# Kernel optimization log

Measured on AMD Instinct MI355X. Metric: run time of the kernel, lower is better.

Reference implementation:

```python
"""One inference step of a 1-layer hybrid streaming encoder (parallel head groups, Hymba-style).

Per layer: adaLN(c)-modulated RMSNorm -> ONE combined input projection whose columns are split between
  * forgetting-attention heads (FoX): q, k, v (8 heads x 64) and 8 per-head forget-gate logits
  * a short gated convolution group (LFM2 style): gates B, C and input u (512 channels = 8 groups x 64)
Each group's output is RMS-normalised, the two are concatenated and mapped by ONE output projection,
then an adaLN-gated residual add; then an adaLN-modulated squared-ReLU MLP; final adaLN RMSNorm.

Inputs:
  x_prompt (BATCH, SEQ, D_MODEL), x_sample (DEC_BATCH, DEC_SEQ, D_MODEL)
  cache_k, cache_v (DEPTH, DEC_BATCH, PAST_LEN, N_ATT_HEADS, HEAD_DIM)
  cache_logf       (DEPTH, DEC_BATCH, PAST_LEN, N_ATT_HEADS)   per-row log forget values
  cache_conv       (DEPTH, DEC_BATCH, CONV_WIDTH-1, CONV_DIM)  last conv input rows
  c_prompt (BATCH, D_MODEL), c_sample (DEC_BATCH, D_MODEL)      conditioning vectors
  weights (leading DEPTH axis for per-layer arrays)
Returns the tuple:
  (y_prompt (BATCH, SEQ, D_MODEL), y_sample (DEC_BATCH, DEC_SEQ, D_MODEL),
   new_k_prompt (DEPTH, BATCH, SEQ, H, HD), new_v_prompt (DEPTH, BATCH, SEQ, H, HD),
   new_logf_prompt (DEPTH, BATCH, SEQ, H), new_conv_prompt (DEPTH, BATCH, CONV_WIDTH-1, CONV_DIM),
   new_k_sample (DEPTH, DEC_BATCH, DEC_SEQ, H, HD), new_v_sample (DEPTH, DEC_BATCH, DEC_SEQ, H, HD),
   new_logf_sample (DEPTH, DEC_BATCH, DEC_SEQ, H), new_conv_sample (DEPTH, DEC_BATCH, CONV_WIDTH-1, CONV_DIM))
"""
import jax, jax.numpy as jnp
from jax import lax

D_MODEL = 1024
BATCH = 16
SEQ = 4096
DEPTH = 1
DEC_BATCH = 8
DEC_SEQ = 16
PAST_LEN = 4096

N_ATT_HEADS = 8
HEAD_DIM = 64
ATT_DIM = N_ATT_HEADS * HEAD_DIM
N_CONV_GROUPS = 8
CONV_DIM = N_CONV_GROUPS * HEAD_DIM
CONV_WIDTH = 3
D_FF = 4 * D_MODEL
Q_BLOCK = 128
NORM_EPS = 1e-6
PROJ_DIM = 3 * ATT_DIM + N_ATT_HEADS + 3 * CONV_DIM
ATT_SCALE = HEAD_DIM ** -0.5


def rmsnorm(x, g):
    xf = x.astype(jnp.float32)
    y = xf * lax.rsqrt(jnp.mean(xf * xf, axis=-1, keepdims=True) + NORM_EPS)
    return (y * g.astype(jnp.float32)).astype(x.dtype)


def modulate(h, shift, scale):
    return h * (1 + scale[:, None, :]) + shift[:, None, :]


def to_heads(t):
    return t.reshape(t.shape[:-1] + (N_ATT_HEADS, HEAD_DIM))


def mix_inputs(h, w_in, b_f):
    p = h @ w_in
    cuts = [ATT_DIM, 2 * ATT_DIM, 3 * ATT_DIM, 3 * ATT_DIM + N_ATT_HEADS,
            3 * ATT_DIM + N_ATT_HEADS + CONV_DIM, 3 * ATT_DIM + N_ATT_HEADS + 2 * CONV_DIM]
    q, k, v, fl, bg, cg, u = jnp.split(p, cuts, axis=-1)
    logf = jax.nn.log_sigmoid(fl.astype(jnp.float32) + b_f.astype(jnp.float32))
    return to_heads(q), to_heads(k), to_heads(v), logf, bg, cg * u


def fox_prompt(q, k, v, logf):
    B, S = q.shape[0], q.shape[1]
    nb = S // Q_BLOCK
    F = jnp.cumsum(logf, axis=1)
    Fk = F.transpose(0, 2, 1)[:, :, None, :]
    qb = q.reshape(B, nb, Q_BLOCK, N_ATT_HEADS, HEAD_DIM).transpose(1, 0, 2, 3, 4)
    Fqb = F.reshape(B, nb, Q_BLOCK, N_ATT_HEADS).transpose(1, 0, 3, 2)
    kpos = jnp.arange(S)

    def block(args):
        qi, fqi, bi = args
        s = jnp.einsum('bqhd,bkhd->bhqk', qi, k, preferred_element_type=jnp.float32) * ATT_SCALE
        s = s + fqi[..., None] - Fk
        qpos = bi * Q_BLOCK + jnp.arange(Q_BLOCK)
        s = jnp.where(kpos[None, :] <= qpos[:, None], s, -jnp.inf)
        p = jax.nn.softmax(s, axis=-1)
        return jnp.einsum('bhqk,bkhd->bqhd', p.astype(v.dtype), v)

    o = lax.map(block, (qb, Fqb, jnp.arange(nb)))
    return o.transpose(1, 0, 2, 3, 4).reshape(B, S, ATT_DIM)


def fox_sample(q, k, v, logf, ck, cv, clogf):
    B, T = q.shape[0], q.shape[1]
    P = ck.shape[1]
    k_all = jnp.concatenate([ck.astype(k.dtype), k], axis=1)
    v_all = jnp.concatenate([cv.astype(v.dtype), v], axis=1)
    F = jnp.cumsum(jnp.concatenate([clogf.astype(jnp.float32), logf], axis=1), axis=1)
    Fq = F[:, P:].transpose(0, 2, 1)[..., None]
    Fk = F.transpose(0, 2, 1)[:, :, None, :]
    s = jnp.einsum('bqhd,bkhd->bhqk', q, k_all, preferred_element_type=jnp.float32) * ATT_SCALE
    s = s + Fq - Fk
    mask = jnp.arange(P + T)[None, :] <= (P + jnp.arange(T))[:, None]
    s = jnp.where(mask, s, -jnp.inf)
    p = jax.nn.softmax(s, axis=-1)
    o = jnp.einsum('bhqk,bkhd->bqhd', p.astype(v_all.dtype), v_all)
    return o.reshape(B, T, ATT_DIM)


def short_conv(u, prev, w_conv):
    ue = jnp.concatenate([prev.astype(u.dtype), u], axis=1)
    y = lax.conv_general_dilated(ue, w_conv[:, None, :].astype(u.dtype), window_strides=(1,),
                                 padding='VALID', dimension_numbers=('NWC', 'WIO', 'NWC'),
                                 feature_group_count=CONV_DIM)
    return y, ue[:, -(CONV_WIDTH - 1):]


def run_layer(x, c, w_ada, b_ada, g1, g2, w_in, b_f, w_conv, g_att, g_conv, w_out, w_up, w_down,
              attend, conv_prev):
    sh1, sc1, gt1, sh2, sc2, gt2 = jnp.split(jax.nn.silu(c) @ w_ada + b_ada, 6, axis=-1)
    h = modulate(rmsnorm(x, g1), sh1, sc1)
    q, k, v, logf, bg, u = mix_inputs(h, w_in, b_f)
    att = attend(q, k, v, logf)
    cv, conv_state = short_conv(u, conv_prev, w_conv)
    merged = jnp.concatenate([rmsnorm(att, g_att), rmsnorm(bg * cv, g_conv)], axis=-1)
    x = x + gt1[:, None, :] * (merged @ w_out)
    h = modulate(rmsnorm(x, g2), sh2, sc2)
    x = x + gt2[:, None, :] * (jnp.square(jax.nn.relu(h @ w_up)) @ w_down)
    return x, k, v, logf, conv_state


def setup_inputs(seed: int = 0) -> dict:
    key = jax.random.key(seed)
    ks = jax.random.split(key, 24)

    def nrm(k, shape, scale=1.0):
        return jax.random.normal(k, shape, jnp.float32) * scale

    return {
        'x_prompt': nrm(ks[0], (BATCH, SEQ, D_MODEL)),
        'x_sample': nrm(ks[1], (DEC_BATCH, DEC_SEQ, D_MODEL)),
        'cache_k': nrm(ks[2], (DEPTH, DEC_BATCH, PAST_LEN, N_ATT_HEADS, HEAD_DIM)),
        'cache_v': nrm(ks[3], (DEPTH, DEC_BATCH, PAST_LEN, N_ATT_HEADS, HEAD_DIM)),
        'cache_logf': jax.nn.log_sigmoid(3.0 + nrm(ks[4], (DEPTH, DEC_BATCH, PAST_LEN, N_ATT_HEADS))),
        'cache_conv': nrm(ks[5], (DEPTH, DEC_BATCH, CONV_WIDTH - 1, CONV_DIM), 0.5),
        'c_prompt': nrm(ks[6], (BATCH, D_MODEL)),
        'c_sample': nrm(ks[7], (DEC_BATCH, D_MODEL)),
        'w_ada': nrm(ks[8], (DEPTH, D_MODEL, 6 * D_MODEL), 0.2 * D_MODEL ** -0.5),
        'b_ada': nrm(ks[9], (DEPTH, 6 * D_MODEL), 0.01),
        'g_norm1': 1.0 + nrm(ks[10], (DEPTH, D_MODEL), 0.05),
        'g_norm2': 1.0 + nrm(ks[11], (DEPTH, D_MODEL), 0.05),
        'w_in': nrm(ks[12], (DEPTH, D_MODEL, PROJ_DIM), D_MODEL ** -0.5),
        'b_f': 3.0 + nrm(ks[13], (DEPTH, N_ATT_HEADS), 0.5),
        'w_conv': nrm(ks[14], (DEPTH, CONV_WIDTH, CONV_DIM), CONV_WIDTH ** -0.5),
        'g_attn_out': 1.0 + nrm(ks[15], (DEPTH, ATT_DIM), 0.05),
        'g_conv_out': 1.0 + nrm(ks[16], (DEPTH, CONV_DIM), 0.05),
        'w_out': nrm(ks[17], (DEPTH, D_MODEL, D_MODEL), D_MODEL ** -0.5),
        'w_up': nrm(ks[18], (DEPTH, D_MODEL, D_FF), D_MODEL ** -0.5),
        'w_down': nrm(ks[19], (DEPTH, D_FF, D_MODEL), D_FF ** -0.5),
        'w_ada_final': nrm(ks[20], (D_MODEL, 2 * D_MODEL), 0.2 * D_MODEL ** -0.5),
        'b_ada_final': nrm(ks[21], (2 * D_MODEL,), 0.01),
        'g_final': 1.0 + nrm(ks[22], (D_MODEL,), 0.05),
    }


def reference(x_prompt, x_sample, cache_k, cache_v, cache_logf, cache_conv, c_prompt, c_sample,
              w_ada, b_ada, g_norm1, g_norm2, w_in, b_f, w_conv, g_attn_out, g_conv_out, w_out,
              w_up, w_down, w_ada_final, b_ada_final, g_final):
    xp, xs = x_prompt, x_sample
    kp, vp, lp, cp = [], [], [], []
    ksl, vsl, lsl, csl = [], [], [], []
    for l in range(DEPTH):
        lw = (w_ada[l], b_ada[l], g_norm1[l], g_norm2[l], w_in[l], b_f[l], w_conv[l],
              g_attn_out[l], g_conv_out[l], w_out[l], w_up[l], w_down[l])
        prev0 = jnp.zeros((xp.shape[0], CONV_WIDTH - 1, CONV_DIM), xp.dtype)
        xp, k1, v1, f1, s1 = run_layer(xp, c_prompt, *lw, fox_prompt, prev0)
        ck, cv, cf = cache_k[l], cache_v[l], cache_logf[l]
        attend_s = lambda q, k, v, f, ck=ck, cv=cv, cf=cf: fox_sample(q, k, v, f, ck, cv, cf)
        xs, k2, v2, f2, s2 = run_layer(xs, c_sample, *lw, attend_s, cache_conv[l])
        kp.append(k1); vp.append(v1); lp.append(f1); cp.append(s1)
        ksl.append(k2); vsl.append(v2); lsl.append(f2); csl.append(s2)

    def final(x, c):
        sh, sc = jnp.split(jax.nn.silu(c) @ w_ada_final + b_ada_final, 2, axis=-1)
        return modulate(rmsnorm(x, g_final), sh, sc)

    y_prompt = final(xp, c_prompt)
    y_sample = final(xs, c_sample)
    return (y_prompt, y_sample,
            jnp.stack(kp), jnp.stack(vp), jnp.stack(lp), jnp.stack(cp),
            jnp.stack(ksl), jnp.stack(vsl), jnp.stack(lsl), jnp.stack(csl))
```

## Files before the change

kernel.hip:

```cpp
#include <hip/hip_runtime.h>
#include <hip/hip_cooperative_groups.h>
#include <cstdio>
#include <cstdint>
#include <cmath>
namespace cg = cooperative_groups;

constexpr int MP = 65536;
constexpr int MS = 128;
constexpr int MPAD = 65792;
constexpr int DMODEL = 1024, FFD = 4096, NIN = 3072, PROJ = 3080;
constexpr float NORM_EPS = 1e-6f;
constexpr float LOG2E = 1.4426950408889634f;
constexpr float QSCALE = 0.125f * 1.4426950408889634f;
constexpr size_t O_YP = 0, O_YS = 67108864, O_KP = 67239936, O_VP = 100794368, O_LP = 134348800, O_CP = 134873088,
                 O_KS = 134889472, O_VS = 134955008, O_LS = 135020544, O_CS = 135021568;
constexpr size_t MiB = 1u << 20;
constexpr size_t WS_WIN = 0, WS_WOUT = 6 * MiB, WS_WUP = 8 * MiB, WS_WDN = 16 * MiB;
constexpr size_t WS_MOD = 24 * MiB, WS_MODF = 24 * MiB + 640 * 1024, WS_GM2 = 24 * MiB + 896 * 1024, WS_BU = 25 * MiB;
constexpr size_t WS_SST = 25 * MiB + 512 * 1024;
constexpr size_t WS_FS = 26 * MiB, WS_FSS = 28 * MiB, WS_PART = 30 * MiB, WS_SS = 32 * MiB;
constexpr size_t WS_R1 = 40 * MiB;
constexpr size_t R1_XN = WS_R1, R1_Q = WS_R1 + (size_t)MPAD * 2048;
constexpr size_t BUF512 = (size_t)MPAD * 512;
constexpr size_t WS_X1 = WS_R1 + 514 * MiB;
// ... 202 lines not shown
        if (wr == 1) PG8_BAR;
        PG8_WAIT_V(4); PG8_BAR;
        PG8_STAGE(PG8_SB(1, 0), cB + kstep, voffB); PG8_STAGE(PG8_SA(1, 0), cA + kstep, voffA); PG8_STAGE(PG8_SB(1, 1), cB + hstep + kstep, voffB);
        PG8_WAIT_V(6); PG8_BAR;
    }
    for (;;) {
        const bool has_next = S.next(ui + 1, nxt);
        const char* nA = has_next ? (const char*)g.A + (size_t)nxt.pm * tstep : cA; const char* nB = has_next ? (const char*)g.Bt + (size_t)nxt.pn * tstep : cB;
        for (int t = 0; t < nt; t += 2) {
            const bool last = (t == nt - 2);
            const char* a1 = cA + (size_t)(t + 1) * kstep;
            const char* a2 = last ? nA : cA + (size_t)(t + 2) * kstep; const char* b2 = last ? nB : cB + (size_t)(t + 2) * kstep;
            const char* a3 = a2 + kstep; const char* b3 = b2 + kstep;
            if (last && has_next) S.a_ready(nxt);
            if constexpr (SP2) {
            PG8_LDB(B0, 0, 0); PG8_LDB(B1, 0, 1); PG8_SCHED; PG8_LDA(At, 0, 0); PG8_STAGE(PG8_SA(1, 1), a1 + hstep, voffA);
            PG8_WAIT_V(8); PG8_WAIT_L(0); PG8_BAR; PG8_MMA(0, 0, At, B0); PG8_MMA(0, 1, At, B1); PG8_BAR; PG8_SCHED;
            PG8_LDA(At, 0, 1); PG8_STAGE(PG8_SB(0, 0), b2, voffB); PG8_STAGE(PG8_SB(0, 1), b2 + hstep, voffB); PG8_STAGE(PG8_SA(0, 0), a2, voffA);
            PG8_WAIT_V(8); PG8_WAIT_L(0); PG8_BAR; PG8_MMA(1, 0, At, B0); PG8_MMA(1, 1, At, B1); PG8_BAR; PG8_SCHED;
            PG8_LDB(B0, 1, 0); PG8_LDB(B1, 1, 1); PG8_SCHED; PG8_LDA(At, 1, 0); PG8_STAGE(PG8_SA(0, 1), a2 + hstep, voffA);
            PG8_WAIT_V(8); PG8_WAIT_L(0); PG8_BAR; PG8_MMA(0, 0, At, B0); PG8_MMA(0, 1, At, B1); PG8_BAR; PG8_SCHED;
            PG8_LDA(At, 1, 1); PG8_STAGE(PG8_SB(1, 0), b3, voffB); PG8_STAGE(PG8_SB(1, 1), b3 + hstep, voffB); PG8_STAGE(PG8_SA(1, 0), a3, voffA);
            PG8_WAIT_V(8); PG8_WAIT_L(0); PG8_BAR; PG8_MMA(1, 0, At, B0); PG8_MMA(1, 1, At, B1); PG8_BAR; PG8_SCHED;
            } else {
            PG8_LDB(B0, 0, 0); PG8_SCHED; PG8_LDA(At, 0, 0); PG8_STAGE(PG8_SA(1, 1), a1 + hstep, voffA);
            PG8_WAIT_L(8); PG8_BAR; PG8_WAIT_L(0); PG8_MMA(0, 0, At, B0); PG8_BAR; PG8_SCHED;
            PG8_LDB(B1, 0, 1); PG8_STAGE(PG8_SB(0, 0), b2, voffB);
            PG8_BAR; PG8_WAIT_L(0); PG8_MMA(0, 1, At, B1); PG8_BAR;
            PG8_LDA(At, 0, 1); PG8_STAGE(PG8_SA(0, 0), a2, voffA);
            PG8_BAR; PG8_WAIT_L(0); PG8_MMA(1, 0, At, B0); PG8_BAR; PG8_SCHED;
            PG8_STAGE(PG8_SB(0, 1), b2 + hstep, voffB);
            PG8_WAIT_V(6); PG8_BAR; PG8_MMA(1, 1, At, B1); PG8_BAR;
            PG8_LDB(B0, 1, 0); PG8_SCHED; PG8_LDA(At, 1, 0); PG8_STAGE(PG8_SA(0, 1), a2 + hstep, voffA);
            PG8_WAIT_L(8); PG8_BAR; PG8_WAIT_L(0); PG8_MMA(0, 0, At, B0); PG8_BAR; PG8_SCHED;
            PG8_LDB(B1, 1, 1); PG8_STAGE(PG8_SB(1, 0), b3, voffB);
            PG8_BAR; PG8_WAIT_L(0); PG8_MMA(0, 1, At, B1); PG8_BAR;
            PG8_LDA(At, 1, 1); PG8_STAGE(PG8_SA(1, 0), a3, voffA);
            PG8_BAR; PG8_WAIT_L(0); PG8_MMA(1, 0, At, B0); PG8_BAR; PG8_SCHED;
            PG8_STAGE(PG8_SB(1, 1), b3 + hstep, voffB);
            PG8_WAIT_V(6); PG8_BAR; PG8_MMA(1, 1, At, B1); PG8_BAR;
            }
        }
        if constexpr (ALIGN_EPI) { if (wr == 0) PG8_BAR; }
        if constexpr (!Epi::AFTER_DRAIN) { E(acc, cur, wr, wc, fr, fq); S.done(cur); }
        if (!has_next) break;
#pragma unroll
        for (int a = 0; a < 2; ++a)
#pragma unroll
            for (int b = 0; b < 2; ++b)
#pragma unroll
                for (int m = 0; m < 4; ++m)
#pragma unroll
                    for (int n = 0; n < 2; ++n) acc[a][b][m][n] = (f32x4){0.f, 0.f, 0.f, 0.f};
        cur = nxt; cA = nA; cB = nB; ++ui;
        if constexpr (ALIGN_EPI) { if (wr == 1) PG8_BAR; }
    }
    PG8_WAIT_V(0);
    if constexpr (!ALIGN_EPI) { if (wr == 0) PG8_BAR; }
    PG8_BAR;
    if constexpr (Epi::AFTER_DRAIN) { E.fused(acc, cur, wr, wc, fr, fq, lds, wid, lane); S.done(cur); }
#undef PG8_SA
#undef PG8_SB
#undef PG8_STAGE
#undef PG8_LDA
#undef PG8_LDB
#undef PG8_MMA
#undef PG8_WAIT_V
#undef PG8_WAIT_L
#undef PG8_BAR
#undef PG8_SCHED
}
}

#define LAS __attribute__((address_space(3)))
typedef unsigned short bf16;
typedef float f32x4 __attribute__((ext_vector_type(4)));
typedef unsigned u32x4 __attribute__((ext_vector_type(4)));
typedef unsigned u32x2 __attribute__((ext_vector_type(2)));
typedef short bf16x8 __attribute__((ext_vector_type(8)));
typedef short s16x4 __attribute__((ext_vector_type(4)));
typedef float f32x16 __attribute__((ext_vector_type(16)));
#define LDS_WAIT() asm volatile("s_waitcnt lgkmcnt(0)" ::: "memory")
__device__ __forceinline__ float wave_sum(float v) {
#pragma unroll
    for (int o = 1; o < 64; o <<= 1) v += __shfl_xor(v, o);
    return v;
}
__device__ __forceinline__ float wave_max(float v) {
#pragma unroll
    for (int o = 1; o < 64; o <<= 1) v = fmaxf(v, __shfl_xor(v, o));
    return v;
}
__device__ __forceinline__ float bf2f(unsigned b) { return __uint_as_float(b << 16); }
__device__ __forceinline__ unsigned f2bf(float f) { unsigned u = __float_as_uint(f); return (u + 0x7fffu + ((u >> 16) & 1u)) >> 16; }
__device__ __forceinline__ unsigned pk2(float lo, float hi) { return pg8::cvt_pk_bf16(lo, hi); }
__device__ __forceinline__ void unpack8(const u32x4 w, float (&v)[8]) {
    v[0] = bf2f(w.x & 0xffffu); v[1] = __uint_as_float(w.x & 0xffff0000u); v[2] = bf2f(w.y & 0xffffu); v[3] = __uint_as_float(w.y & 0xffff0000u);
    v[4] = bf2f(w.z & 0xffffu); v[5] = __uint_as_float(w.z & 0xffff0000u); v[6] = bf2f(w.w & 0xffffu); v[7] = __uint_as_float(w.w & 0xffff0000u);
}
__device__ __forceinline__ u32x4 pack8f(const float (&v)[8]) { u32x4 w; w.x = pk2(v[0], v[1]); w.y = pk2(v[2], v[3]); w.z = pk2(v[4], v[5]); w.w = pk2(v[6], v[7]); return w; }

struct Args { const float* in[23]; float* out; unsigned char* ws; };
enum { I_XP = 0, I_XS, I_CK, I_CV, I_CLF, I_CCONV, I_CP, I_CS, I_WADA, I_BADA, I_G1, I_G2, I_WIN, I_BF, I_WCONV, I_GATT, I_GCONV, I_WOUT, I_WUP, I_WDN, I_WADAF, I_BADAF, I_GF };

constexpr int NWAVES = 8, NTHR = 512;
constexpr int RING_BYTES = 131072, LDS_BYTES = 147456;

__device__ __forceinline__ void gemv24_group(const LAS float* A, LAS float* red, const float* W, int pitch, int col0, const float* bias, float* out, int opitch, int tid) {
    const int c = tid & 31, kg = tid >> 5;
    float acc[24];
#pragma unroll
    for (int r = 0; r < 24; ++r) acc[r] = 0.f;
    const float* wp = W + (size_t)(kg * 64) * pitch + col0 + c;
    const LAS float* ap = A + kg * 64;
#pragma unroll 2
    for (int k4 = 0; k4 < 16; ++k4) {
        const float w0 = wp[0], w1 = wp[pitch], w2 = wp[2 * (size_t)pitch], w3 = wp[3 * (size_t)pitch]; wp += 4 * (size_t)pitch;
#pragma unroll
        for (int r = 0; r < 24; ++r) { const f32x4 a = *(const LAS f32x4*)(ap + r * 1024 + k4 * 4); acc[r] += (a[0] * w0 + a[1] * w1) + (a[2] * w2 + a[3] * w3); }
    }
#pragma unroll
    for (int r = 0; r < 24; ++r) acc[r] += __shfl_xor(acc[r], 32);
    const int wid = tid >> 6, lane = tid & 63;
    if (lane < 32) {
#pragma unroll
        for (int r = 0; r < 24; ++r) red[(wid * 24 + r) * 32 + c] = acc[r];
    }
    __syncthreads();
    for (int o = tid; o < 768; o += NTHR) {
        const int r = o >> 5, cc = o & 31; float s = 0.f;
#pragma unroll
        for (int w = 0; w < 8; ++w) s += red[(w * 24 + r) * 32 + cc];
        if (bias) s += bias[col0 + cc];
        out[(size_t)r * opitch + col0 + cc] = s;
    }
    __syncthreads();
}

__device__ __forceinline__ void transpose_item(const float* W, int pitch, int K, bf16* WT, int k0, int nsrc0, int ndst0, LAS float* scr, int lane) {
#pragma unroll 8
    for (int i = 0; i < 32; ++i) { const int kk = 2 * i + (lane >> 5); scr[kk * 33 + (lane & 31)] = W[(size_t)(k0 + kk) * pitch + nsrc0 + (lane & 31)]; }
    LDS_WAIT(); asm volatile("" ::: "memory");
    const int c = lane & 7;
#pragma unroll
    for (int j = 0; j < 4; ++j) { const int n = (lane >> 3) + 8 * j; const LAS float* s = scr + (8 * c) * 33 + n;
        u32x4 o; o.x = pk2(s[0 * 33], s[1 * 33]); o.y = pk2(s[2 * 33], s[3 * 33]); o.z = pk2(s[4 * 33], s[5 * 33]); o.w = pk2(s[6 * 33], s[7 * 33]);
        *(u32x4*)(WT + (size_t)(ndst0 + n) * K + k0 + 8 * c) = o; }
    LDS_WAIT(); asm volatile("" ::: "memory");
}

namespace att {
constexpr int SEQ = 4096, D = 64, DM = 512, QB = 256, QBLK = 32, KVBLK = 64, NW = 8;
constexpr int SLOTB = 8192;
constexpr int LDS_K = 0, LDS_V = 2 * SLOTB, LDS_WS = 4 * SLOTB, LDS_OST = LDS_WS + 2048, LDS_F = LDS_OST + NW * 4096, LDS_END = LDS_F + 16384;
static_assert(LDS_END <= RING_BYTES, "attention LDS");
__device__ __forceinline__ int crow(int r, int hi) { return (r & 3) + 8 * (r >> 2) + 4 * hi; }
__device__ __forceinline__ void cmask(f32x16& p0, f32x16& p1, int jb, int qrel, int hi) {
    const float NEG = -INFINITY; const int kb = 64 * jb + 4 * hi;
#pragma unroll
    for (int r = 0; r < 16; ++r) { const int kv = kb + (r & 3) + 8 * (r >> 2); if (kv > qrel) p0[r] = NEG; if (kv + 32 > qrel) p1[r] = NEG; }
}
__device__ __forceinline__ void glds16(const void* gsrc, unsigned lds_dst) { unsigned keep;
    asm volatile("s_mov_b32 %0, m0\n\ts_mov_b32 m0, %2\n\ts_nop 0\n\tglobal_load_lds_dwordx4 %1, off\n\ts_mov_b32 m0, %0" : "=&s"(keep) : "v"(gsrc), "s"(lds_dst) : "memory"); }
__device__ __forceinline__ float max3f(float a, float b, float c) { return fmaxf(fmaxf(a, b), c); }
__device__ __forceinline__ float rowmax(const f32x16& p0, const f32x16& p1) {
    float a = max3f(p0[0], p0[1], p1[0]), b = max3f(p0[2], p0[3], p1[1]); a = max3f(a, p1[2], p1[3]);
#pragma unroll
    for (int r = 4; r < 16; r += 4) { a = max3f(a, p0[r], p0[r + 1]); b = max3f(b, p0[r + 2], p0[r + 3]); a = max3f(a, p1[r], p1[r + 1]); b = max3f(b, p1[r + 2], p1[r + 3]); }
    const float m = fmaxf(a, b);
    auto rr = __builtin_amdgcn_permlane32_swap(__float_as_uint(m), __float_as_uint(m), false, false);
    return fmaxf(__uint_as_float(rr[0]), __uint_as_float(rr[1]));
}
#define ATT_WAIT_BAR0() asm volatile("s_waitcnt vmcnt(0) lgkmcnt(0)\n\ts_barrier" ::: "memory")
__device__ __forceinline__ void qkt(f32x16& p0, f32x16& p1, const LAS char* Kslot, const bf16x8* qr, const f32x16& cin, int r32, int hi) {
    const LAS char* kb = Kslot + hi * 1024 + r32 * 16;
#pragma unroll
    for (int d0 = 0; d0 < 4; ++d0) {
        const bf16x8 b0 = *(const LAS bf16x8*)(kb + d0 * 2048);
        const bf16x8 b1 = *(const LAS bf16x8*)(kb + d0 * 2048 + 512);
        if (d0 == 0) { p0 = __builtin_amdgcn_mfma_f32_32x32x16_bf16(b0, qr[0], cin, 0, 0, 0); p1 = __builtin_amdgcn_mfma_f32_32x32x16_bf16(b1, qr[0], cin, 0, 0, 0); }
        else { p0 = __builtin_amdgcn_mfma_f32_32x32x16_bf16(b0, qr[d0], p0, 0, 0, 0); p1 = __builtin_amdgcn_mfma_f32_32x32x16_bf16(b1, qr[d0], p1, 0, 0, 0); }
    }
}
__device__ __forceinline__ void pv(f32x16* o, int vb, bf16x8 pa0, bf16x8 pa1, bf16x8 pa2, bf16x8 pa3) {
    s16x4 lo[2][4], hi[2][4];
#pragma unroll
    for (int d0 = 0; d0 < 2; ++d0)
#pragma unroll
        for (int ks = 0; ks < 4; ++ks) {
            asm volatile("ds_read_b64_tr_b16 %0,%1 offset:%c2" : "=&v"(lo[d0][ks]) : "v"(vb), "i"(d0 * 4096 + ks * 1024) : "memory");
            asm volatile("ds_read_b64_tr_b16 %0,%1 offset:%c2" : "=&v"(hi[d0][ks]) : "v"(vb), "i"(d0 * 4096 + ks * 1024 + 512) : "memory"); }
    asm volatile("s_waitcnt lgkmcnt(0)" ::: "memory"); __builtin_amdgcn_sched_barrier(0);
#define ATT_PK(d, k) (bf16x8){lo[d][k][0], lo[d][k][1], lo[d][k][2], lo[d][k][3], hi[d][k][0], hi[d][k][1], hi[d][k][2], hi[d][k][3]}
    o[0] = __builtin_amdgcn_mfma_f32_32x32x16_bf16(pa0, ATT_PK(0, 0), o[0], 0, 0, 0);
    o[1] = __builtin_amdgcn_mfma_f32_32x32x16_bf16(pa0, ATT_PK(1, 0), o[1], 0, 0, 0);
    o[0] = __builtin_amdgcn_mfma_f32_32x32x16_bf16(pa1, ATT_PK(0, 1), o[0], 0, 0, 0);
    o[1] = __builtin_amdgcn_mfma_f32_32x32x16_bf16(pa1, ATT_PK(1, 1), o[1], 0, 0, 0);
    o[0] = __builtin_amdgcn_mfma_f32_32x32x16_bf16(pa2, ATT_PK(0, 2), o[0], 0, 0, 0);
    o[1] = __builtin_amdgcn_mfma_f32_32x32x16_bf16(pa2, ATT_PK(1, 2), o[1], 0, 0, 0);
    o[0] = __builtin_amdgcn_mfma_f32_32x32x16_bf16(pa3, ATT_PK(0, 3), o[0], 0, 0, 0);
    o[1] = __builtin_amdgcn_mfma_f32_32x32x16_bf16(pa3, ATT_PK(1, 3), o[1], 0, 0, 0);
#undef ATT_PK
}
__device__ __forceinline__ void attn_unit(int b, int h, int qb, const bf16* Q, const bf16* __restrict__ K, const bf16* __restrict__ V, bf16* O, const float* __restrict__ F2g, LAS char* shm) {
    int tid_ = threadIdx.x; asm volatile("" : "+v"(tid_));
    const int tid = tid_, lane = tid & 63, r32 = lane & 31, hi = lane >> 5; const int wid = __builtin_amdgcn_readfirstlane(tid >> 6);
    const long rowbase = (long)b * SEQ; const int q0 = qb * QB;
    const bf16* Qw = Q + (rowbase + q0 + wid * QBLK) * DM + h * D;
    const bf16* Kh = K + rowbase * DM + h * D, *Vh = V + rowbase * DM + h * D;
    const unsigned lds0 = (unsigned)(uintptr_t)shm;
    LAS float* wsf = (LAS float*)(shm + LDS_WS) + wid * 64;
    LAS float* Fl = (LAS float*)(shm + LDS_F);
    const bf16* ksrc = Kh + (long)lane * DM + wid * 8;
    const bf16* vsrc = Vh + (long)(16 * (wid & 3) + (lane >> 2)) * DM + (wid >> 2) * 32 + (lane & 3) * 8;
    const unsigned kdst = lds0 + LDS_K + wid * 1024, vdst = lds0 + LDS_V + wid * 1024;
#define DMA_K(t, slot) glds16(ksrc + (long)(t) * KVBLK * DM, (unsigned)__builtin_amdgcn_readfirstlane(kdst + (slot)))
#define DMA_V(t, slot) glds16(vsrc + (long)(t) * KVBLK * DM, (unsigned)__builtin_amdgcn_readfirstlane(vdst + (slot)))
    const int vb0 = (int)(lds0 + LDS_V) + ((lane >> 4) & 1) * 32 + (lane & 3) * 8 + (4 * hi + ((lane & 15) >> 2)) * 64;
    const int NT = (q0 + QB) / KVBLK;
    DMA_K(0, 0); DMA_V(0, 0);
    for (int i = tid; i < NT * 64; i += NTHR) Fl[i] = F2g[i];
    bf16x8 qr[4];
#pragma unroll
    for (int d0 = 0; d0 < 4; ++d0) qr[d0] = *reinterpret_cast<const bf16x8*>(&Qw[(long)r32 * DM + d0 * 16 + hi * 8]);
    const float fqv = F2g[q0 + wid * QBLK + r32];
    f32x16 cin;
#pragma unroll
    for (int r = 0; r < 16; ++r) cin[r] = fqv;
    float mref = 0.f, l_reg = 0.f; f32x16 o[2];
#pragma unroll
    for (int r = 0; r < 16; ++r) { o[0][r] = 0.f; o[1][r] = 0.f; }
    const int qrel = wid * QBLK + r32;
    for (int t = 0; t < NT; ++t) {
        const int slot = (t & 1) * SLOTB;
        ATT_WAIT_BAR0();
        if (t + 1 < NT) { DMA_K(t + 1, slot ^ SLOTB); DMA_V(t + 1, slot ^ SLOTB); }
        const int jb = t - (NT - 4);
        if (jb >= 0 && 64 * jb > wid * QBLK + 31) continue;
        f32x16 p0, p1;
        qkt(p0, p1, (const LAS char*)(shm + LDS_K + slot), qr, cin, r32, hi);
#pragma unroll
        for (int g = 0; g < 4; ++g) {
            const f32x4 f0 = *(const LAS f32x4*)(Fl + 64 * t + 8 * g + 4 * hi), f1 = *(const LAS f32x4*)(Fl + 64 * t + 32 + 8 * g + 4 * hi);
#pragma unroll
            for (int j = 0; j < 4; ++j) { p0[4 * g + j] -= f0[j]; p1[4 * g + j] -= f1[j]; }
        }
        if (jb >= 0) cmask(p0, p1, jb, qrel, hi);
        const float rm = rowmax(p0, p1);
        bool resc = false;
        if (t == 0 || __any(rm > 8.0f)) {
            const float dl = (t == 0) ? rm : fmaxf(rm, 0.f);
            mref += dl;
#pragma unroll
            for (int r = 0; r < 16; ++r) { p0[r] -= dl; p1[r] -= dl; }
#pragma unroll
            for (int r = 0; r < 16; ++r) cin[r] = fqv - mref;
            if (t != 0) { const float f = __builtin_amdgcn_exp2f(-dl); l_reg *= f; if (hi == 0) wsf[r32] = f; resc = true; }
        }
        float sacc = 0.f;
#pragma unroll
        for (int r = 0; r < 16; ++r) { p0[r] = __builtin_amdgcn_exp2f(p0[r]); p1[r] = __builtin_amdgcn_exp2f(p1[r]); sacc += p0[r] + p1[r]; }
        l_reg += sacc;
        u32x4 pw0, pw1, pw2, pw3;
        pw0 = (u32x4){pk2(p0[0], p0[1]), pk2(p0[2], p0[3]), pk2(p0[4], p0[5]), pk2(p0[6], p0[7])};
        pw1 = (u32x4){pk2(p0[8], p0[9]), pk2(p0[10], p0[11]), pk2(p0[12], p0[13]), pk2(p0[14], p0[15])};
        pw2 = (u32x4){pk2(p1[0], p1[1]), pk2(p1[2], p1[3]), pk2(p1[4], p1[5]), pk2(p1[6], p1[7])};
        pw3 = (u32x4){pk2(p1[8], p1[9]), pk2(p1[10], p1[11]), pk2(p1[12], p1[13]), pk2(p1[14], p1[15])};
        if (resc) {
            LDS_WAIT();
#pragma unroll
            for (int r = 0; r < 16; ++r) { const float f = wsf[crow(r, hi)]; o[0][r] *= f; o[1][r] *= f; }
        }
        pv(o, vb0 + slot, __builtin_bit_cast(bf16x8, pw0), __builtin_bit_cast(bf16x8, pw1), __builtin_bit_cast(bf16x8, pw2), __builtin_bit_cast(bf16x8, pw3));
    }
    { auto rr = __builtin_amdgcn_permlane32_swap(__float_as_uint(l_reg), __float_as_uint(l_reg), false, false); l_reg = __uint_as_float(rr[0]) + __uint_as_float(rr[1]); }
    if (hi == 0) wsf[32 + r32] = l_reg; LDS_WAIT();
    float rli[16];
#pragma unroll
    for (int r = 0; r < 16; ++r) rli[r] = __builtin_amdgcn_rcpf(wsf[32 + crow(r, hi)]);
    bf16* Ow = O + (rowbase + q0 + wid * QBLK) * DM + h * D;
    { LAS bf16* stg = (LAS bf16*)(shm + LDS_OST) + wid * 2048;
#pragma unroll
      for (int r = 0; r < 16; ++r) { const int orow = crow(r, hi);
#pragma unroll
        for (int d0 = 0; d0 < 2; ++d0) stg[orow * 64 + d0 * 32 + r32] = (bf16)f2bf(o[d0][r] * rli[r]); }
      LDS_WAIT();
#pragma unroll
      for (int i = 0; i < 4; ++i) { const int row = i * 8 + (lane >> 3), ch = lane & 7; const u32x4 v = *(const LAS u32x4*)(stg + row * 64 + ch * 8); *(u32x4*)(Ow + (long)row * DM + ch * 8) = v; } }
    asm volatile("s_waitcnt vmcnt(0) lgkmcnt(0)\n\ts_barrier" ::: "memory");
#undef DMA_K
#undef DMA_V
}
}

__device__ __forceinline__ void attn_sample_unit(int b, int h, int sp, const Args& a, LAS char* shm) {
    const int tid = threadIdx.x, lane = tid & 63; const int wid = __builtin_amdgcn_readfirstlane(tid >> 6);
    LAS float* qs = (LAS float*)shm;
    LAS float* ps = (LAS float*)(shm + 4096) + wid * 1024;
    LAS float* red = (LAS float*)(shm + 4096 + 32768);
    const bf16* Qb = (const bf16*)(a.ws + R1_Q) + (size_t)(MP + 16 * b) * 512 + h * 64;
    for (int i = tid; i < 1024; i += NTHR) qs[i] = bf2f(Qb[(i >> 6) * 512 + (i & 63)]);
    const float* F = (const float*)(a.ws + WS_FSS) + (size_t)(b * 8 + h) * 4112;
    __syncthreads();
    float m[16], ll[16], o[16];
#pragma unroll
    for (int i = 0; i < 16; ++i) { m[i] = -1e30f; ll[i] = 0.f; o[i] = 0.f; }
    const int nch = (sp == 3 && wid == 0) ? 3 : 2;
    for (int ch = 0; ch < nch; ++ch) {
        int key0, nvalid; const float* kbase; const float* vbase;
        if (ch < 2) { key0 = 1024 * sp + 128 * wid + 64 * ch; nvalid = 64; const size_t off = ((size_t)(b * 4096 + key0) * 8 + h) * 64; kbase = a.in[I_CK] + off; vbase = a.in[I_CV] + off; }
        else { key0 = 4096; nvalid = 16; const size_t off = ((size_t)(b * 16) * 8 + h) * 64; kbase = a.out + O_KS + off; vbase = a.out + O_VS + off; }
        const bool valid = lane < nvalid; const int key = key0 + lane;
        const float* kp = kbase + (size_t)(valid ? lane : 0) * 512;
        float s[16];
#pragma unroll
        for (int i = 0; i < 16; ++i) s[i] = 0.f;
#pragma unroll 4
        for (int d4 = 0; d4 < 16; ++d4) {
            const f32x4 kk = *(const f32x4*)(kp + 4 * d4);
#pragma unroll
            for (int i = 0; i < 16; ++i) { const f32x4 q4 = *(const LAS f32x4*)(qs + i * 64 + 4 * d4); s[i] += (q4[0] * kk[0] + q4[1] * kk[1]) + (q4[2] * kk[2] + q4[3] * kk[3]); }
        }
        const float fk = F[valid ? key : 0];
#pragma unroll
        for (int i = 0; i < 16; ++i) {
            float sv = s[i] + (F[4096 + i] - fk);
            if (!valid || key > 4096 + i) sv = -INFINITY;
            const float cm = wave_max(sv), mn = fmaxf(m[i], cm), al = __builtin_amdgcn_exp2f(m[i] - mn), p = __builtin_amdgcn_exp2f(sv - mn);
            ll[i] = ll[i] * al + p; o[i] *= al; m[i] = mn; s[i] = p;
        }
#pragma unroll
        for (int i4 = 0; i4 < 4; ++i4) *(LAS f32x4*)(ps + lane * 16 + 4 * i4) = (f32x4){s[4 * i4], s[4 * i4 + 1], s[4 * i4 + 2], s[4 * i4 + 3]};
        LDS_WAIT();
#pragma unroll 8
        for (int k = 0; k < nvalid; ++k) {
            const float v = vbase[(size_t)k * 512 + lane];
#pragma unroll
            for (int i4 = 0; i4 < 4; ++i4) { const f32x4 p4 = *(const LAS f32x4*)(ps + k * 16 + 4 * i4);
                o[4 * i4] += p4[0] * v; o[4 * i4 + 1] += p4[1] * v; o[4 * i4 + 2] += p4[2] * v; o[4 * i4 + 3] += p4[3] * v; }
        }
        LDS_WAIT();
    }
#pragma unroll
    for (int i = 0; i < 16; ++i) ll[i] = wave_sum(ll[i]);
#pragma unroll
    for (int i = 0; i < 16; ++i) red[(wid * 16 + i) * 66 + lane] = o[i];
    if (lane == 0) {
#pragma unroll
        for (int i = 0; i < 16; ++i) { red[(wid * 16 + i) * 66 + 64] = m[i]; red[(wid * 16 + i) * 66 + 65] = ll[i]; }
    }
    __syncthreads();
    {
        const int i = tid >> 5, dd = tid & 31;
        float M = -1e30f;
#pragma unroll
        for (int w = 0; w < 8; ++w) M = fmaxf(M, red[(w * 16 + i) * 66 + 64]);
        float L = 0.f, O0 = 0.f, O1 = 0.f;
#pragma unroll
        for (int w = 0; w < 8; ++w) { const float f = __builtin_amdgcn_exp2f(red[(w * 16 + i) * 66 + 64] - M); L += red[(w * 16 + i) * 66 + 65] * f; O0 += red[(w * 16 + i) * 66 + dd] * f; O1 += red[(w * 16 + i) * 66 + dd + 32] * f; }
        float* pp = (float*)(a.ws + WS_PART) + ((size_t)((b * 8 + h) * 4 + sp) * 16 + i) * 66;
        pp[dd] = O0; pp[dd + 32] = O1; if (dd == 0) { pp[64] = M; pp[65] = L; }
    }
    __syncthreads();
}

__device__ __forceinline__ void scan_seq(int seq, const Args& a, LAS float* sm) {
    const int tid = threadIdx.x, lane = tid & 63, wid = tid >> 6;
    const bool smp = seq >= 128; const int s = smp ? seq - 128 : seq; const int b = s >> 3, h = s & 7;
    const float* src = smp ? a.in[I_CLF] + (size_t)(b * 4096) * 8 + h : a.out + O_LP + (size_t)(b * 4096) * 8 + h;
    float v[8]; float run = 0.f;
#pragma unroll
    for (int i = 0; i < 8; ++i) { run += src[(size_t)(tid * 8 + i) * 8]; v[i] = run; }
    float inc = run;
#pragma unroll
    for (int o = 1; o < 64; o <<= 1) { const float t = __shfl_up(inc, o); if (lane >= o) inc += t; }
    if (lane == 63) sm[wid] = inc;
    __syncthreads();
    float off = inc - run;
    for (int w = 0; w < wid; ++w) off += sm[w];
    float* dst = smp ? (float*)(a.ws + WS_FSS) + (size_t)s * 4112 : (float*)(a.ws + WS_FS) + (size_t)s * 4096;
#pragma unroll
    for (int i = 0; i < 8; ++i) dst[tid * 8 + i] = (off + v[i]) * LOG2E;
    if (smp && tid == NTHR - 1) {
        float r2 = off + v[7];
        for (int i = 0; i < 16; ++i) { r2 += a.out[O_LS + (size_t)(b * 16 + i) * 8 + h]; dst[4096 + i] = r2 * LOG2E; }
    }
    __syncthreads();
}

__device__ __forceinline__ f32x4 thin_gemm(const bf16* A, int lda, const bf16* Bt, int ldb, int kbeg, int klen, int n0, int wave, int lane) {
    const int fr = lane & 15, fq = lane >> 4;
    const bf16* ap = A + (size_t)(16 * wave + fr) * lda + kbeg + 8 * fq;
    const bf16* bp = Bt + (size_t)(n0 + fr) * ldb + kbeg + 8 * fq;
    f32x4 acc0 = {0.f, 0.f, 0.f, 0.f}, acc1 = {0.f, 0.f, 0.f, 0.f};
#pragma unroll 4
    for (int k = 0; k < klen; k += 64) {
        const bf16x8 a0 = *(const bf16x8*)(ap + k), b0 = *(const bf16x8*)(bp + k), a1 = *(const bf16x8*)(ap + k + 32), b1 = *(const bf16x8*)(bp + k + 32);
        acc0 = __builtin_amdgcn_mfma_f32_16x16x32_bf16(b0, a0, acc0, 0, 0, 0);
        acc1 = __builtin_amdgcn_mfma_f32_16x16x32_bf16(b1, a1, acc1, 0, 0, 0);
    }
    return acc0 + acc1;
}

#ifndef REP_GEMM
#define REP_GEMM 1
#endif
__global__ void __launch_bounds__(NTHR, 2) hymba_fwd(Args a) {
    extern __shared__ __attribute__((aligned(16))) unsigned char lds_raw[];
    LAS unsigned char* lds = (LAS unsigned char*)lds_raw;
    cg::grid_group grid = cg::this_grid();
    const int tid = threadIdx.x, lane = tid & 63; const int wave = __builtin_amdgcn_readfirstlane(tid >> 6);
    const int G = gridDim.x, bx = blockIdx.x;
    const int vcu = (G % 8 == 0) ? (bx % 8) * (G / 8) + bx / 8 : bx;
    const int gw = vcu * NWAVES + wave, NGW = G * NWAVES;
    unsigned char* ws = a.ws;
    float* mod = (float*)(ws + WS_MOD); float* modf = (float*)(ws + WS_MODF); float* gm2 = (float*)(ws + WS_GM2); float* BU = (float*)(ws + WS_BU);
    bf16* Win_t = (bf16*)(ws + WS_WIN); bf16* Wout_t = (bf16*)(ws + WS_WOUT); bf16* Wup_t = (bf16*)(ws + WS_WUP); bf16* Wdn_t = (bf16*)(ws + WS_WDN);
    bf16* XN = (bf16*)(ws + R1_XN); bf16* QB = (bf16*)(ws + R1_Q); bf16* Hb = (bf16*)(ws + WS_R1);
    float* SST = (float*)(ws + WS_SST);
    float* X1 = (float*)(ws + WS_X1); bf16* A2 = (bf16*)(ws + WS_A2); float* SS = (float*)(ws + WS_SS);

    {
        LAS float* A = (LAS float*)lds; LAS float* red = (LAS float*)(lds + 98304);
        for (int i = tid; i < 24 * 1024; i += NTHR) { const int r = i >> 10, k = i & 1023; const float c = (r < 16) ? a.in[I_CP][r * 1024 + k] : a.in[I_CS][(r - 16) * 1024 + k]; A[i] = c / (1.f + __expf(-c)); }
        __syncthreads();
        for (int grp = bx; grp < 256; grp += G) {
            const int col = grp * 32;
// ... 271 lines not shown
```

Before: 2.939 ms.

## Software-pipeline attention loop: triple-buffer K/V and overlap next QK^T with current PV

```diff
diff --git a/kernel.hip b/kernel.hip
--- a/kernel.hip
+++ b/kernel.hip
@@ -378,7 +378,8 @@
 namespace att {
 constexpr int SEQ = 4096, D = 64, DM = 512, QB = 256, QBLK = 32, KVBLK = 64, NW = 8;
 constexpr int SLOTB = 8192;
-constexpr int LDS_K = 0, LDS_V = 2 * SLOTB, LDS_WS = 4 * SLOTB, LDS_OST = LDS_WS + 2048, LDS_F = LDS_OST + NW * 4096, LDS_END = LDS_F + 16384;
+constexpr int NSLOT = 3;
+constexpr int LDS_K = 0, LDS_V = NSLOT * SLOTB, LDS_WS = 2 * NSLOT * SLOTB, LDS_OST = LDS_WS + 2048, LDS_F = LDS_OST + NW * 4096, LDS_END = LDS_F + 16384;
 static_assert(LDS_END <= RING_BYTES, "attention LDS");
 __device__ __forceinline__ int crow(int r, int hi) { return (r & 3) + 8 * (r >> 2) + 4 * hi; }
 __device__ __forceinline__ void cmask(f32x16& p0, f32x16& p1, int jb, int qrel, int hi) {
@@ -428,6 +429,82 @@
     o[1] = __builtin_amdgcn_mfma_f32_32x32x16_bf16(pa3, ATT_PK(1, 3), o[1], 0, 0, 0);
 #undef ATT_PK
 }
+typedef short v4i16_t __attribute__((ext_vector_type(4)));
+__device__ __forceinline__ s16x4 vtr(const LAS char* p) { return __builtin_bit_cast(s16x4, __builtin_amdgcn_ds_read_tr16_b64_v4i16((LAS v4i16_t*)p)); }
+#define SGB(mask, n) __builtin_amdgcn_sched_group_barrier(mask, n, 0)
+template <bool MASK, bool HASNEXT>
+__device__ __forceinline__ void att_step(f32x16& p0, f32x16& p1, f32x16& n0, f32x16& n1, f32x16 (&o)[2], float& l_reg, float& mref, f32x16& cin, const bf16x8 (&qr)[4],
+                                         const LAS char* Kn, const LAS char* Vc, const LAS float* Fn, int jbn, int qrel, int r32, int hi, float fqv, LAS float* wsf) {
+    bf16x8 kf[8];
+    if constexpr (HASNEXT) {
+        const LAS char* kb = Kn + hi * 1024 + r32 * 16;
+#pragma unroll
+        for (int d0 = 0; d0 < 4; ++d0) { kf[2 * d0] = *(const LAS bf16x8*)(kb + d0 * 2048); kf[2 * d0 + 1] = *(const LAS bf16x8*)(kb + d0 * 2048 + 512); }
+    }
+    if constexpr (HASNEXT) {
+        n0 = __builtin_amdgcn_mfma_f32_32x32x16_bf16(kf[0], qr[0], cin, 0, 0, 0); n1 = __builtin_amdgcn_mfma_f32_32x32x16_bf16(kf[1], qr[0], cin, 0, 0, 0);
+#pragma unroll
+        for (int d0 = 1; d0 < 4; ++d0) { n0 = __builtin_amdgcn_mfma_f32_32x32x16_bf16(kf[2 * d0], qr[d0], n0, 0, 0, 0); n1 = __builtin_amdgcn_mfma_f32_32x32x16_bf16(kf[2 * d0 + 1], qr[d0], n1, 0, 0, 0); }
+    }
+    float sacc = 0.f;
+#pragma unroll
+    for (int r = 0; r < 16; ++r) { p0[r] = __builtin_amdgcn_exp2f(p0[r]); p1[r] = __builtin_amdgcn_exp2f(p1[r]); }
+#pragma unroll
+    for (int r = 0; r < 16; ++r) sacc += p0[r] + p1[r];
+    l_reg += sacc;
+    u32x4 pw0, pw1, pw2, pw3;
+    pw0 = (u32x4){pk2(p0[0], p0[1]), pk2(p0[2], p0[3]), pk2(p0[4], p0[5]), pk2(p0[6], p0[7])};
+    pw1 = (u32x4){pk2(p0[8], p0[9]), pk2(p0[10], p0[11]), pk2(p0[12], p0[13]), pk2(p0[14], p0[15])};
+    pw2 = (u32x4){pk2(p1[0], p1[1]), pk2(p1[2], p1[3]), pk2(p1[4], p1[5]), pk2(p1[6], p1[7])};
+    pw3 = (u32x4){pk2(p1[8], p1[9]), pk2(p1[10], p1[11]), pk2(p1[12], p1[13]), pk2(p1[14], p1[15])};
+    if constexpr (HASNEXT) {
+#pragma unroll
+        for (int i = 0; i < 8; ++i) { SGB(0x008, 1); SGB(0x400, 4); SGB(0x002, 6); }
+    }
+    __builtin_amdgcn_sched_barrier(0);
+    s16x4 vlo[2][4], vhi[2][4];
+#pragma unroll
+    for (int d0 = 0; d0 < 2; ++d0)
+#pragma unroll
+        for (int ks = 0; ks < 4; ++ks) { vlo[d0][ks] = vtr(Vc + d0 * 4096 + ks * 1024); vhi[d0][ks] = vtr(Vc + d0 * 4096 + ks * 1024 + 512); }
+    const bf16x8 pa[4] = {__builtin_bit_cast(bf16x8, pw0), __builtin_bit_cast(bf16x8, pw1), __builtin_bit_cast(bf16x8, pw2), __builtin_bit_cast(bf16x8, pw3)};
+#define ATT_VF(d, k) (bf16x8){vlo[d][k][0], vlo[d][k][1], vlo[d][k][2], vlo[d][k][3], vhi[d][k][0], vhi[d][k][1], vhi[d][k][2], vhi[d][k][3]}
+#pragma unroll
+    for (int ks = 0; ks < 4; ++ks) {
+        o[0] = __builtin_amdgcn_mfma_f32_32x32x16_bf16(pa[ks], ATT_VF(0, ks), o[0], 0, 0, 0);
+        o[1] = __builtin_amdgcn_mfma_f32_32x32x16_bf16(pa[ks], ATT_VF(1, ks), o[1], 0, 0, 0);
+    }
+#undef ATT_VF
+    float rm = 0.f;
+    if constexpr (HASNEXT) {
+#pragma unroll
+        for (int g = 0; g < 4; ++g) {
+            const f32x4 f0 = *(const LAS f32x4*)(Fn + 8 * g + 4 * hi), f1 = *(const LAS f32x4*)(Fn + 32 + 8 * g + 4 * hi);
+#pragma unroll
+            for (int j = 0; j < 4; ++j) { n0[4 * g + j] -= f0[j]; n1[4 * g + j] -= f1[j]; }
+        }
+        if constexpr (MASK) cmask(n0, n1, jbn, qrel, hi);
+        rm = rowmax(n0, n1);
+#pragma unroll
+        for (int i = 0; i < 8; ++i) { SGB(0x008, 1); SGB(0x002, 8); }
+    }
+    __builtin_amdgcn_sched_barrier(0);
+    if constexpr (HASNEXT) {
+        if (__any(rm > 8.0f)) {
+            const float dl = fmaxf(rm, 0.f);
+            mref += dl;
+#pragma unroll
+            for (int r = 0; r < 16; ++r) { n0[r] -= dl; n1[r] -= dl; }
+#pragma unroll
+            for (int r = 0; r < 16; ++r) cin[r] = fqv - mref;
+            const float f = __builtin_amdgcn_exp2f(-dl); l_reg *= f;
+            if (hi == 0) wsf[r32] = f;
+            LDS_WAIT();
+#pragma unroll
+            for (int r = 0; r < 16; ++r) { const float g = wsf[crow(r, hi)]; o[0][r] *= g; o[1][r] *= g; }
+        }
+    }
+}
 __device__ __forceinline__ void attn_unit(int b, int h, int qb, const bf16* Q, const bf16* __restrict__ K, const bf16* __restrict__ V, bf16* O, const float* __restrict__ F2g, LAS char* shm) {
     int tid_ = threadIdx.x; asm volatile("" : "+v"(tid_));
     const int tid = tid_, lane = tid & 63, r32 = lane & 31, hi = lane >> 5; const int wid = __builtin_amdgcn_readfirstlane(tid >> 6);
@@ -442,9 +519,10 @@
     const unsigned kdst = lds0 + LDS_K + wid * 1024, vdst = lds0 + LDS_V + wid * 1024;
 #define DMA_K(t, slot) glds16(ksrc + (long)(t) * KVBLK * DM, (unsigned)__builtin_amdgcn_readfirstlane(kdst + (slot)))
 #define DMA_V(t, slot) glds16(vsrc + (long)(t) * KVBLK * DM, (unsigned)__builtin_amdgcn_readfirstlane(vdst + (slot)))
-    const int vb0 = (int)(lds0 + LDS_V) + ((lane >> 4) & 1) * 32 + (lane & 3) * 8 + (4 * hi + ((lane & 15) >> 2)) * 64;
+    const LAS char* Kb = (const LAS char*)(shm + LDS_K);
+    const LAS char* vp0 = (const LAS char*)(shm + LDS_V) + ((lane >> 4) & 1) * 32 + (lane & 3) * 8 + (4 * hi + ((lane & 15) >> 2)) * 64;
     const int NT = (q0 + QB) / KVBLK;
-    DMA_K(0, 0); DMA_V(0, 0);
+    DMA_K(0, 0); DMA_V(0, 0); DMA_K(1, SLOTB); DMA_V(1, SLOTB); DMA_K(2, 2 * SLOTB);
     for (int i = tid; i < NT * 64; i += NTHR) Fl[i] = F2g[i];
     bf16x8 qr[4];
 #pragma unroll
@@ -457,48 +535,50 @@
 #pragma unroll
     for (int r = 0; r < 16; ++r) { o[0][r] = 0.f; o[1][r] = 0.f; }
     const int qrel = wid * QBLK + r32;
-    for (int t = 0; t < NT; ++t) {
-        const int slot = (t & 1) * SLOTB;
-        ATT_WAIT_BAR0();
-        if (t + 1 < NT) { DMA_K(t + 1, slot ^ SLOTB); DMA_V(t + 1, slot ^ SLOTB); }
-        const int jb = t - (NT - 4);
-        if (jb >= 0 && 64 * jb > wid * QBLK + 31) continue;
-        f32x16 p0, p1;
-        qkt(p0, p1, (const LAS char*)(shm + LDS_K + slot), qr, cin, r32, hi);
-#pragma unroll
-        for (int g = 0; g < 4; ++g) {
-            const f32x4 f0 = *(const LAS f32x4*)(Fl + 64 * t + 8 * g + 4 * hi), f1 = *(const LAS f32x4*)(Fl + 64 * t + 32 + 8 * g + 4 * hi);
-#pragma unroll
-            for (int j = 0; j < 4; ++j) { p0[4 * g + j] -= f0[j]; p1[4 * g + j] -= f1[j]; }
-        }
-        if (jb >= 0) cmask(p0, p1, jb, qrel, hi);
-        const float rm = rowmax(p0, p1);
-        bool resc = false;
-        if (t == 0 || __any(rm > 8.0f)) {
-            const float dl = (t == 0) ? rm : fmaxf(rm, 0.f);
-            mref += dl;
-#pragma unroll
-            for (int r = 0; r < 16; ++r) { p0[r] -= dl; p1[r] -= dl; }
-#pragma unroll
-            for (int r = 0; r < 16; ++r) cin[r] = fqv - mref;
-            if (t != 0) { const float f = __builtin_amdgcn_exp2f(-dl); l_reg *= f; if (hi == 0) wsf[r32] = f; resc = true; }
-        }
-        float sacc = 0.f;
-#pragma unroll
-        for (int r = 0; r < 16; ++r) { p0[r] = __builtin_amdgcn_exp2f(p0[r]); p1[r] = __builtin_amdgcn_exp2f(p1[r]); sacc += p0[r] + p1[r]; }
-        l_reg += sacc;
-        u32x4 pw0, pw1, pw2, pw3;
-        pw0 = (u32x4){pk2(p0[0], p0[1]), pk2(p0[2], p0[3]), pk2(p0[4], p0[5]), pk2(p0[6], p0[7])};
-        pw1 = (u32x4){pk2(p0[8], p0[9]), pk2(p0[10], p0[11]), pk2(p0[12], p0[13]), pk2(p0[14], p0[15])};
-        pw2 = (u32x4){pk2(p1[0], p1[1]), pk2(p1[2], p1[3]), pk2(p1[4], p1[5]), pk2(p1[6], p1[7])};
-        pw3 = (u32x4){pk2(p1[8], p1[9]), pk2(p1[10], p1[11]), pk2(p1[12], p1[13]), pk2(p1[14], p1[15])};
-        if (resc) {
-            LDS_WAIT();
-#pragma unroll
-            for (int r = 0; r < 16; ++r) { const float f = wsf[crow(r, hi)]; o[0][r] *= f; o[1][r] *= f; }
-        }
-        pv(o, vb0 + slot, __builtin_bit_cast(bf16x8, pw0), __builtin_bit_cast(bf16x8, pw1), __builtin_bit_cast(bf16x8, pw2), __builtin_bit_cast(bf16x8, pw3));
-    }
+    ATT_WAIT_BAR0();
+    f32x16 p0, p1;
+    qkt(p0, p1, Kb, qr, cin, r32, hi);
+#pragma unroll
+    for (int g = 0; g < 4; ++g) {
+        const f32x4 f0 = *(const LAS f32x4*)(Fl + 8 * g + 4 * hi), f1 = *(const LAS f32x4*)(Fl + 32 + 8 * g + 4 * hi);
+#pragma unroll
+        for (int j = 0; j < 4; ++j) { p0[4 * g + j] -= f0[j]; p1[4 * g + j] -= f1[j]; }
+    }
+    if (NT == 4) cmask(p0, p1, 0, qrel, hi);
+    { const float rm = rowmax(p0, p1); mref = rm;
+#pragma unroll
+      for (int r = 0; r < 16; ++r) { p0[r] -= rm; p1[r] -= rm; cin[r] = fqv - mref; } }
+    int sk = SLOTB, sv = 0;
+#define ATT_TOP(t) do { if ((t) + 2 < NT) asm volatile("s_waitcnt vmcnt(2) lgkmcnt(0)\n\ts_barrier" ::: "memory"); \
+        else if ((t) + 1 < NT) asm volatile("s_waitcnt vmcnt(1) lgkmcnt(0)\n\ts_barrier" ::: "memory"); else ATT_WAIT_BAR0(); \
+        if ((t) + 3 < NT) DMA_K((t) + 3, sv); if ((t) + 2 < NT) DMA_V((t) + 2, (sv == 0 ? 2 * SLOTB : sv - SLOTB)); } while (0)
+#define ATT_ROT() do { sk = (sk == 2 * SLOTB ? 0 : sk + SLOTB); sv = (sv == 2 * SLOTB ? 0 : sv + SLOTB); } while (0)
+    int t = 0;
+    f32x16 pb0, pb1;
+    for (; t + 6 < NT; t += 2) {
+        ATT_TOP(t);
+        att_step<false, true>(p0, p1, pb0, pb1, o, l_reg, mref, cin, qr, Kb + sk, vp0 + sv, Fl + 64 * (t + 1), 0, qrel, r32, hi, fqv, wsf);
+        ATT_ROT();
+        ATT_TOP(t + 1);
+        att_step<false, true>(pb0, pb1, p0, p1, o, l_reg, mref, cin, qr, Kb + sk, vp0 + sv, Fl + 64 * (t + 2), 0, qrel, r32, hi, fqv, wsf);
+        ATT_ROT();
+    }
+    for (; t + 5 < NT; ++t) {
+        ATT_TOP(t);
+        att_step<false, true>(p0, p1, pb0, pb1, o, l_reg, mref, cin, qr, Kb + sk, vp0 + sv, Fl + 64 * (t + 1), 0, qrel, r32, hi, fqv, wsf);
+        p0 = pb0; p1 = pb1;
+        ATT_ROT();
+    }
+    for (; t + 1 < NT; ++t) {
+        ATT_TOP(t);
+        att_step<true, true>(p0, p1, pb0, pb1, o, l_reg, mref, cin, qr, Kb + sk, vp0 + sv, Fl + 64 * (t + 1), (t + 1) - (NT - 4), qrel, r32, hi, fqv, wsf);
+        p0 = pb0; p1 = pb1;
+        ATT_ROT();
+    }
+    ATT_TOP(t);
+    att_step<false, false>(p0, p1, pb0, pb1, o, l_reg, mref, cin, qr, Kb + sk, vp0 + sv, Fl, 0, qrel, r32, hi, fqv, wsf);
+#undef ATT_TOP
+#undef ATT_ROT
     { auto rr = __builtin_amdgcn_permlane32_swap(__float_as_uint(l_reg), __float_as_uint(l_reg), false, false); l_reg = __uint_as_float(rr[0]) + __uint_as_float(rr[1]); }
     if (hi == 0) wsf[32 + r32] = l_reg; LDS_WAIT();
     float rli[16];
```

Result: no change. 2.899 ms (-1.4%).
